# Kernel tuning notes

Measured on AMD Instinct MI355X. Metric: run time of the kernel, lower is better.

The kernel has to match this reference:

```python
"""Hybrid chunk-causal streaming-encoder block (DEPTH layers, adaLN-conditioned).

Each layer:
  1. adaLN: silu(c) -> (shift, scale, gate) for the mixer and channel-mixer sub-layers.
  2. Mixer sub-layer (Hymba-style parallel head groups). RMSNorm + modulate, then ONE combined
     input projection whose columns are partitioned between two head groups:
       A: short gated convolution  y_A = B * conv_w3(C * xa)  (8 heads x 64 channels)
       B: Griffin recurrent block  y_B = RG-LRU(conv_w4(xr)) * gelu(gr)  (8 heads x 64 channels)
     Each group output gets a per-head RMSNorm; the groups are concatenated and passed
     through ONE output projection, then added to the residual with the adaLN gate.
  3. Channel sub-layer: RMSNorm + modulate, PEER product-key retrieval over
     N_KEYS^2 single-neuron experts (8 heads, top-16), adaLN-gated residual add.
Final RMSNorm.

Inputs:  x (BATCH, SEQ, D_MODEL) f32, c (BATCH, D_MODEL) f32, per-layer parameters stacked
         along a leading DEPTH axis.
Output:  (BATCH, SEQ, D_MODEL).
Both token mixers are strictly causal per frame, which implies chunk-causality for CHUNK.
"""
import jax, jax.numpy as jnp
from jax import lax

D_MODEL = 1024
BATCH = 8
SEQ = 8192
DEPTH = 1


MIX_WIDTH = D_MODEL
CONV_W = MIX_WIDTH // 2
LRU_W = MIX_WIDTH - CONV_W
N_CONV_HEADS = 8
N_LRU_HEADS = 8
LRU_HD = LRU_W // N_LRU_HEADS
SHORT_CONV_K = 3
LRU_CONV_K = 4
LRU_C = 8.0
N_IN = 3 * CONV_W + 2 * LRU_W

PEER_HEADS = 8
PEER_TOPK = 16
N_KEYS = 128
N_EXPERTS = N_KEYS * N_KEYS
PEER_DK = 128
PEER_DK_HALF = PEER_DK // 2
PEER_BLOCK = 128

EPS = 1e-6


def rmsnorm(x, g):
    x32 = x.astype(jnp.float32)
    y = x32 * lax.rsqrt(jnp.mean(x32 * x32, axis=-1, keepdims=True) + EPS)
    return y.astype(x.dtype) * g


def head_rmsnorm(y, g, n_heads):
    b, s, w = y.shape
    yh = y.reshape(b, s, n_heads, w // n_heads).astype(jnp.float32)
    yh = yh * lax.rsqrt(jnp.mean(yh * yh, axis=-1, keepdims=True) + EPS)
    return yh.reshape(b, s, w).astype(y.dtype) * g


def modulate(h, shift, scale):
    return h * (1.0 + scale[:, None, :]) + shift[:, None, :]


def causal_dwconv(x, w):
    k_w = w.shape[0]
    s = x.shape[1]
    xp = jnp.pad(x, ((0, 0), (k_w - 1, 0), (0, 0)))
    out = xp[:, 0:s] * w[0]
    for k in range(1, k_w):
        out = out + xp[:, k:k + s] * w[k]
    return out


def rg_lru(xr, w_r, b_r, w_i, b_i, lam):
    b, s, _ = xr.shape
    xh = xr.reshape(b, s, N_LRU_HEADS, LRU_HD)
    r = jax.nn.sigmoid(jnp.einsum('bshi,hij->bshj', xh, w_r) + b_r).astype(jnp.float32)
    i = jax.nn.sigmoid(jnp.einsum('bshi,hij->bshj', xh, w_i) + b_i).astype(jnp.float32)
    log_a = -LRU_C * r * jax.nn.softplus(-lam.astype(jnp.float32))
    a = jnp.exp(log_a)
    u = jnp.sqrt(-jnp.expm1(2.0 * log_a)) * (i * xh.astype(jnp.float32))

    def combine(e1, e2):
        a1, b1 = e1
        a2, b2 = e2
        return a1 * a2, a2 * b1 + b2

    _, h = lax.associative_scan(combine, (a, u), axis=1)
    return h.reshape(b, s, LRU_W).astype(xr.dtype)


def peer(h, w_q, sub_keys, expert_u, expert_v):
    b, s, d = h.shape
    t = b * s
    hb = h.reshape(t // PEER_BLOCK, PEER_BLOCK, d)
    kk = PEER_TOPK * PEER_TOPK

    def block(xb):
        p = xb.shape[0]
        q = (xb @ w_q).reshape(p, PEER_HEADS, 2, PEER_DK_HALF)
        sc = jnp.einsum('phcd,hcnd->phcn', q, sub_keys).astype(jnp.float32)
        top_s, top_i = lax.top_k(sc, PEER_TOPK)
        cand_s = (top_s[:, :, 0, :, None] + top_s[:, :, 1, None, :]).reshape(p, PEER_HEADS, kk)
        cand_i = (top_i[:, :, 0, :, None] * N_KEYS + top_i[:, :, 1, None, :]).reshape(p, PEER_HEADS, kk)
        best_s, best_pos = lax.top_k(cand_s, PEER_TOPK)
        idx = jnp.take_along_axis(cand_i, best_pos, axis=-1)
        g = jax.nn.softmax(best_s, axis=-1)
        u_sel = expert_u[idx]
        act = jax.nn.gelu(jnp.einsum('phkd,pd->phk', u_sel, xb), approximate=False)
        coef = (g * act.astype(jnp.float32)).astype(xb.dtype)
        return jnp.einsum('phk,phkd->pd', coef, expert_v[idx])

    return lax.map(block, hb).reshape(b, s, d)


def setup_inputs(seed: int = 0) -> dict:
    key = jax.random.key(seed)
    ks = jax.random.split(key, 24)
    f32 = jnp.float32
    L = DEPTH

    def nrm(k, shape, scale):
        return jax.random.normal(k, shape, f32) * scale

    a8 = jax.random.uniform(ks[13], (L, N_LRU_HEADS, LRU_HD), f32, 0.9, 0.999)
    a_base = a8 ** (1.0 / LRU_C)
    lru_lambda = jnp.log(a_base) - jnp.log1p(-a_base)

    return {
        "x": nrm(ks[0], (BATCH, SEQ, D_MODEL), 1.0),
        "c": nrm(ks[1], (BATCH, D_MODEL), 1.0),
        "w_ada": nrm(ks[2], (L, D_MODEL, 6 * D_MODEL), 0.5 * D_MODEL ** -0.5),
        "b_ada": nrm(ks[3], (L, 6 * D_MODEL), 0.02),
        "norm1_g": 1.0 + nrm(ks[4], (L, D_MODEL), 0.02),
        "w_in": nrm(ks[5], (L, D_MODEL, N_IN), D_MODEL ** -0.5),
        "conv_a_w": nrm(ks[6], (L, SHORT_CONV_K, CONV_W), SHORT_CONV_K ** -0.5),
        "conv_b_w": nrm(ks[7], (L, LRU_CONV_K, LRU_W), LRU_CONV_K ** -0.5),
        "conv_b_b": nrm(ks[8], (L, LRU_W), 0.02),
        "w_r": nrm(ks[9], (L, N_LRU_HEADS, LRU_HD, LRU_HD), LRU_HD ** -0.5),
        "b_r": nrm(ks[10], (L, N_LRU_HEADS, LRU_HD), 0.02),
        "w_i": nrm(ks[11], (L, N_LRU_HEADS, LRU_HD, LRU_HD), LRU_HD ** -0.5),
        "b_i": nrm(ks[12], (L, N_LRU_HEADS, LRU_HD), 0.02),
        "lru_lambda": lru_lambda,
        "gn_a": 1.0 + nrm(ks[14], (L, CONV_W), 0.02),
        "gn_b": 1.0 + nrm(ks[15], (L, LRU_W), 0.02),
        "w_out": nrm(ks[16], (L, MIX_WIDTH, D_MODEL), MIX_WIDTH ** -0.5),
        "norm2_g": 1.0 + nrm(ks[17], (L, D_MODEL), 0.02),
        "w_q": nrm(ks[18], (L, D_MODEL, PEER_HEADS * PEER_DK), D_MODEL ** -0.5),
        "sub_keys": nrm(ks[19], (L, PEER_HEADS, 2, N_KEYS, PEER_DK_HALF), PEER_DK_HALF ** -0.5),
        "expert_u": nrm(ks[20], (L, N_EXPERTS, D_MODEL), D_MODEL ** -0.5),
        "expert_v": nrm(ks[21], (L, N_EXPERTS, D_MODEL), PEER_HEADS ** -0.5),
        "final_g": 1.0 + nrm(ks[22], (D_MODEL,), 0.02),
    }


def reference(x, c, w_ada, b_ada, norm1_g, w_in, conv_a_w, conv_b_w, conv_b_b,
              w_r, b_r, w_i, b_i, lru_lambda, gn_a, gn_b, w_out,
              norm2_g, w_q, sub_keys, expert_u, expert_v, final_g):
    c_act = jax.nn.silu(c)
    for l in range(DEPTH):
        ada = c_act @ w_ada[l] + b_ada[l]
        sh1, sc1, g1, sh2, sc2, g2 = jnp.split(ada, 6, axis=-1)

        h = modulate(rmsnorm(x, norm1_g[l]), sh1, sc1)
        z = h @ w_in[l]
        gate_b, gate_c, xa, xr, gr = jnp.split(
            z, [CONV_W, 2 * CONV_W, 3 * CONV_W, 3 * CONV_W + LRU_W], axis=-1)

        y_a = gate_b * causal_dwconv(gate_c * xa, conv_a_w[l])

        xr = causal_dwconv(xr, conv_b_w[l]) + conv_b_b[l]
        y_b = rg_lru(xr, w_r[l], b_r[l], w_i[l], b_i[l], lru_lambda[l]) * jax.nn.gelu(gr)

        y = jnp.concatenate([head_rmsnorm(y_a, gn_a[l], N_CONV_HEADS),
                             head_rmsnorm(y_b, gn_b[l], N_LRU_HEADS)], axis=-1) @ w_out[l]
        x = x + g1[:, None, :] * y

        h = modulate(rmsnorm(x, norm2_g[l]), sh2, sc2)
        x = x + g2[:, None, :] * peer(h, w_q[l], sub_keys[l], expert_u[l], expert_v[l])

    return rmsnorm(x, final_g)
```

## Files before the change

kernel.hip:

```cpp
#include <hip/hip_runtime.h>
#include <hip/hip_cooperative_groups.h>
#include <cstdio>
namespace cg = cooperative_groups;

#ifndef MULTI_LAUNCH
#define MULTI_LAUNCH 0
#endif

typedef unsigned short u16;
using bf16x8 = __attribute__((ext_vector_type(8))) short;
using f32x16 = __attribute__((ext_vector_type(16))) float;

#define DEV __device__ __forceinline__
DEV int tidx() { int t = threadIdx.x; asm volatile("" : "+v"(t)); return t; }

constexpr int NT = 512;
constexpr int T_ = 65536;
constexpr int LDS_PHASE = 73728;
constexpr int LDS_BYTES = LDS_PHASE + 16;
constexpr int LROW = 144;
constexpr int STAGE = 256 * LROW;

struct Params {
  const float *x, *c, *w_ada, *b_ada, *norm1_g, *w_in, *conv_a_w, *conv_b_w, *conv_b_b;
// ... 455 lines not shown
DEV void p5_gemm2(const Params& p, int item, char* smem) {
  const int mt = item >> 3, nt = item & 7;
  f32x16 acc[2][2] = {{zero16(), zero16()}, {zero16(), zero16()}};
  gemm_core256(p.ycat, p.WoutT, mt * 256, nt * 128, smem, acc);
  const float* sO = (const float*)smem;
  const int tid = tidx();
  const int b = (mt * 256) >> 13;
  const int row0 = tid >> 4, c8 = tid & 15;
  const float* gp = p.ada + b * 6144 + 2048 + nt * 128 + c8 * 8;
  const float4 g0 = *(const float4*)gp, g1 = *(const float4*)(gp + 4);
#pragma unroll
  for (int half = 0; half < 2; ++half) {
    const float* xp = p.x + (size_t)(mt * 256 + half * 128 + row0) * 1024 + nt * 128 + c8 * 8;
    u16* op = p.x1b + (size_t)(mt * 256 + half * 128 + row0) * 1024 + nt * 128 + c8 * 8;
    float4 xa0 = *(const float4*)xp, xb0 = *(const float4*)(xp + 4);
    float4 xa1 = *(const float4*)(xp + 32 * 1024), xb1 = *(const float4*)(xp + 32 * 1024 + 4);
    stage_acc256(smem, acc, half);
    const float4 xa2 = *(const float4*)(xp + 64 * 1024), xb2 = *(const float4*)(xp + 64 * 1024 + 4);
    const float4 xa3 = *(const float4*)(xp + 96 * 1024), xb3 = *(const float4*)(xp + 96 * 1024 + 4);
#define P5_OUT(I, XA, XB) {                                                                                         \
      const float4 a0 = *(const float4*)(sO + (row0 + 32 * I) * 132 + c8 * 8);                                       \
      const float4 a1 = *(const float4*)(sO + (row0 + 32 * I) * 132 + c8 * 8 + 4);                                   \
      *(uint4*)(op + (size_t)(32 * I) * 1024) =                                                                      \
          make_uint4(pack2(XA.x + g0.x * a0.x, XA.y + g0.y * a0.y), pack2(XA.z + g0.z * a0.z, XA.w + g0.w * a0.w),    \
                     pack2(XB.x + g1.x * a1.x, XB.y + g1.y * a1.y), pack2(XB.z + g1.z * a1.z, XB.w + g1.w * a1.w)); }
    P5_OUT(0, xa0, xb0) P5_OUT(1, xa1, xb1) P5_OUT(2, xa2, xb2) P5_OUT(3, xa3, xb3)
#undef P5_OUT
    __syncthreads();
  }
}

constexpr int P3_WOFF = 71008;
DEV void p3_stage_head(const Params& p, int h, char* smem) {
  float* sWt = (float*)(smem + P3_WOFF);
  const int tid = tidx();
  __syncthreads();
  for (int e = tid; e < 9 * 64; e += NT) {
    const int r = e >> 6, c = e & 63;
    float v;
    if (r < 3) v = p.conv_a_w[r * 512 + h * 64 + c];
    else if (r < 7) v = p.conv_b_w[(r - 3) * 512 + h * 64 + c];
    else if (r == 7) v = p.conv_b_b[h * 64 + c];
    else v = p.gn_a[h * 64 + c];
    sWt[e] = v;
  }
  __syncthreads();
}
DEV void p3_mixer1(const Params& p, int item, char* smem) {
  const int tid = tidx(), lane = tid & 63, w = tid >> 6;
  const int tile = item >> 3, h = item & 7;
  const int t0 = tile * 128;
  const int tb = t0 & 8191;
  const float* sWt = (const float*)(smem + P3_WOFF);
  const uint4 ld_gb0 = *(const uint4*)(p.z + ((size_t)t0 + (tid >> 2)) * 2560 + h * 64 + (tid & 3) * 16);
  const uint4 ld_gb1 = *(const uint4*)(p.z + ((size_t)t0 + (tid >> 2)) * 2560 + h * 64 + (tid & 3) * 16 + 8);
  const int hc_e = h * 64 + (w & 1) * 32 + (lane & 31);
  const float ld_br = p.b_r[hc_e], ld_bi = p.b_i[hc_e], ld_lam = p.lam[hc_e];
  float* sXr = (float*)smem;
  float* sCx = (float*)(smem + 131 * 68 * 4);
  for (int q = tid; q < 131 * 8; q += NT) {
    const int r = q >> 3, c8 = q & 7;
    float f[8];
    if (tb + r - 3 >= 0) {
      const uint4 v = *(const uint4*)(p.z + (size_t)(t0 + r - 3) * 2560 + 1536 + h * 64 + c8 * 8);
      unpack8(v, f);
    } else {
#pragma unroll
      for (int j = 0; j < 8; ++j) f[j] = 0.f;
    }
    *(float4*)(sXr + r * 68 + c8 * 8) = make_float4(f[0], f[1], f[2], f[3]);
    *(float4*)(sXr + r * 68 + c8 * 8 + 4) = make_float4(f[4], f[5], f[6], f[7]);
  }
  for (int q = tid; q < 130 * 8; q += NT) {
    const int r = q >> 3, c8 = q & 7;
    float f[8], g[8];
    if (tb + r - 2 >= 0) {
      const u16* zr = p.z + (size_t)(t0 + r - 2) * 2560 + h * 64 + c8 * 8;
      const uint4 v = *(const uint4*)(zr + 512);
      const uint4 v2 = *(const uint4*)(zr + 1024);
      unpack8(v, f); unpack8(v2, g);
#pragma unroll
      for (int j = 0; j < 8; ++j) f[j] *= g[j];
    } else {
#pragma unroll
      for (int j = 0; j < 8; ++j) f[j] = 0.f;
    }
    *(float4*)(sCx + r * 68 + c8 * 8) = make_float4(f[0], f[1], f[2], f[3]);
    *(float4*)(sCx + r * 68 + c8 * 8 + 4) = make_float4(f[4], f[5], f[6], f[7]);
  }
  __syncthreads();
  const int tl = tid >> 2, q4 = tid & 3;
  const size_t t = (size_t)t0 + tl;
  const int cb = h * 64 + q4 * 16;
  {
    float gb[16], ya[16];
    unpack8(ld_gb0, gb);
    unpack8(ld_gb1, gb + 8);
    float ss = 0.f;
#pragma unroll
    for (int c4 = 0; c4 < 4; ++c4) {
      const float4 w0 = *(const float4*)(sWt + 0 * 64 + q4 * 16 + c4 * 4);
      const float4 w1 = *(const float4*)(sWt + 1 * 64 + q4 * 16 + c4 * 4);
      const float4 w2 = *(const float4*)(sWt + 2 * 64 + q4 * 16 + c4 * 4);
      const float4 x0 = *(const float4*)(sCx + (tl + 0) * 68 + q4 * 16 + c4 * 4);
      const float4 x1 = *(const float4*)(sCx + (tl + 1) * 68 + q4 * 16 + c4 * 4);
      const float4 x2 = *(const float4*)(sCx + (tl + 2) * 68 + q4 * 16 + c4 * 4);
      ya[c4 * 4 + 0] = gb[c4 * 4 + 0] * (w0.x * x0.x + w1.x * x1.x + w2.x * x2.x);
      ya[c4 * 4 + 1] = gb[c4 * 4 + 1] * (w0.y * x0.y + w1.y * x1.y + w2.y * x2.y);
      ya[c4 * 4 + 2] = gb[c4 * 4 + 2] * (w0.z * x0.z + w1.z * x1.z + w2.z * x2.z);
      ya[c4 * 4 + 3] = gb[c4 * 4 + 3] * (w0.w * x0.w + w1.w * x1.w + w2.w * x2.w);
      asm volatile("" ::: "memory");
    }
#pragma unroll
    for (int c = 0; c < 16; ++c) ss += ya[c] * ya[c];
    ss += __shfl_xor(ss, 1, 64);
    ss += __shfl_xor(ss, 2, 64);
    const float rstd = rsqrtf(ss * (1.f / 64.f) + 1e-6f);
    unsigned o[8];
#pragma unroll
    for (int c2 = 0; c2 < 8; ++c2)
      o[c2] = pack2(ya[c2 * 2] * rstd * sWt[8 * 64 + q4 * 16 + c2 * 2], ya[c2 * 2 + 1] * rstd * sWt[8 * 64 + q4 * 16 + c2 * 2 + 1]);
    *(uint4*)(p.ycat + t * 1024 + cb) = make_uint4(o[0], o[1], o[2], o[3]);
    *(uint4*)(p.ycat + t * 1024 + cb + 8) = make_uint4(o[4], o[5], o[6], o[7]);
  }
  unsigned xp[8];
#pragma unroll
  for (int c4 = 0; c4 < 4; ++c4) {
    const float4 w0 = *(const float4*)(sWt + 3 * 64 + q4 * 16 + c4 * 4);
    const float4 w1 = *(const float4*)(sWt + 4 * 64 + q4 * 16 + c4 * 4);
    const float4 w2 = *(const float4*)(sWt + 5 * 64 + q4 * 16 + c4 * 4);
    const float4 w3 = *(const float4*)(sWt + 6 * 64 + q4 * 16 + c4 * 4);
    const float4 bb = *(const float4*)(sWt + 7 * 64 + q4 * 16 + c4 * 4);
    const float4 x0 = *(const float4*)(sXr + (tl + 0) * 68 + q4 * 16 + c4 * 4);
    const float4 x1 = *(const float4*)(sXr + (tl + 1) * 68 + q4 * 16 + c4 * 4);
    const float4 x2 = *(const float4*)(sXr + (tl + 2) * 68 + q4 * 16 + c4 * 4);
    const float4 x3 = *(const float4*)(sXr + (tl + 3) * 68 + q4 * 16 + c4 * 4);
    const float vx = w0.x * x0.x + w1.x * x1.x + w2.x * x2.x + w3.x * x3.x + bb.x;
    const float vy = w0.y * x0.y + w1.y * x1.y + w2.y * x2.y + w3.y * x3.y + bb.y;
    const float vz = w0.z * x0.z + w1.z * x1.z + w2.z * x2.z + w3.z * x3.z + bb.z;
    const float vw = w0.w * x0.w + w1.w * x1.w + w2.w * x2.w + w3.w * x3.w + bb.w;
    xp[c4 * 2] = pack2(vx, vy); xp[c4 * 2 + 1] = pack2(vz, vw);
    asm volatile("" ::: "memory");
  }
  __syncthreads();
  u16* sXp = (u16*)smem;
  *(uint4*)(smem + tl * 144 + q4 * 32) = make_uint4(xp[0], xp[1], xp[2], xp[3]);
  *(uint4*)(smem + tl * 144 + q4 * 32 + 16) = make_uint4(xp[4], xp[5], xp[6], xp[7]);
  __syncthreads();
  const int mt = w >> 1, nt = w & 1;
  f32x16 accR = zero16(), accI = zero16();
#pragma unroll
  for (int kk = 0; kk < 4; ++kk) {
    const bf16x8 a = *(const bf16x8*)(smem + (mt * 32 + (lane & 31)) * 144 + kk * 32 + (lane >> 5) * 16);
    const size_t fo = (size_t)((((h * 2 + nt) * 4 + kk) * 64 + lane)) * 8;
    const bf16x8 br = *(const bf16x8*)(p.WrF + fo);
    const bf16x8 bi = *(const bf16x8*)(p.WiF + fo);
    accR = mfma32(a, br, accR);
    accI = mfma32(a, bi, accI);
  }
  const int j = nt * 32 + (lane & 31);
  const int hc = h * 64 + j;
  float xv[16];
#pragma unroll
  for (int r = 0; r < 16; ++r) xv[r] = bf2f(sXp[(mt * 32 + crow(r, lane)) * 72 + j]);
  __syncthreads();
  float* sLa = (float*)smem;
  float* sU = (float*)(smem + 32768);
  {
    const float br_ = ld_br, bi_ = ld_bi;
    const float sp = log1pf(expf(-ld_lam));
#pragma unroll
    for (int r = 0; r < 16; ++r) {
      const int tl2 = mt * 32 + crow(r, lane);
      const float rr = sigm(accR[r] + br_);
      const float ii = sigm(accI[r] + bi_);
      const float la = -8.f * rr * sp;
      const float u = sqrtf(-expm1f(2.f * la)) * ii * xv[r];
      sLa[tl2 * 64 + j] = la;
      sU[tl2 * 64 + j] = u;
      asm volatile("" ::: "memory");
    }
  }
  __syncthreads();
  const int seg = tid >> 6, ch = tid & 63;
  float* sSegA = (float*)(smem + 65536);
  float* sSegH = sSegA + 512;
  {
    float cum = 0.f, hh = 0.f;
#pragma unroll 4
    for (int i = 0; i < 16; ++i) {
      const int ix = (seg * 16 + i) * 64 + ch;
      const float la = sLa[ix], u = sU[ix];
      hh = __expf(la) * hh + u;
      cum += la;
      sU[ix] = hh; sLa[ix] = cum;
    }
    sSegA[seg * 64 + ch] = cum; sSegH[seg * 64 + ch] = hh;
  }
  __syncthreads();
  {
    float cH = 0.f, cL = 0.f;
#pragma unroll
    for (int s2 = 0; s2 < 7; ++s2) {
      if (s2 < seg) {
        const float A = sSegA[s2 * 64 + ch];
        cH = __expf(A) * cH + sSegH[s2 * 64 + ch];
        cL += A;
      }
    }
#pragma unroll 2
    for (int i = 0; i < 16; ++i) {
      const int ix = (seg * 16 + i) * 64 + ch;
      const float cs = sLa[ix];
      const float lp = cs + cL;
      const float hl = sU[ix] + __expf(cs) * cH;
      const size_t go = (size_t)(t0 + seg * 16 + i) * 512 + h * 64 + ch;
      p.hloc[go] = f2bf(hl);
      p.logP[go] = f2bf(lp);
      if (seg == 7 && i == 15) {
        p.Hend[tile * 512 + h * 64 + ch] = hl;
        p.Pend[tile * 512 + h * 64 + ch] = lp;
      }
    }
  }
  __syncthreads();
}

DEV void p4_mixer2(const Params& p, int item, char* smem) {
  const int tid = tidx();
  const int tile = item >> 3, h = item & 7;
  const int t0 = tile * 128;
  const int b = tile >> 6, cidx = tile & 63;
  float* sSegA = (float*)smem;
  float* sSegH = sSegA + 512;
  float* sCarry = sSegH + 512;
  const int seg = tid >> 6, ch = tid & 63;
  const int tl = tid >> 2, q4 = tid & 3;
  const size_t t = (size_t)t0 + tl;
  const int cb = h * 64 + q4 * 16;
  const uint4 ld_h0 = *(const uint4*)(p.hloc + t * 512 + cb), ld_h1 = *(const uint4*)(p.hloc + t * 512 + cb + 8);
  const uint4 ld_p0 = *(const uint4*)(p.logP + t * 512 + cb), ld_p1 = *(const uint4*)(p.logP + t * 512 + cb + 8);
  const uint4 ld_g0 = *(const uint4*)(p.z + t * 2560 + 2048 + cb), ld_g1 = *(const uint4*)(p.z + t * 2560 + 2048 + cb + 8);
  {
    float A = 0.f, H = 0.f;
#pragma unroll
    for (int i = 0; i < 8; ++i) {
      const int c2 = seg * 8 + i;
      if (c2 < cidx) {
        const size_t o = (size_t)(b * 64 + c2) * 512 + h * 64 + ch;
        const float pl = p.Pend[o];
        H = __expf(pl) * H + p.Hend[o];
        A += pl;
      }
    }
    sSegA[seg * 64 + ch] = A; sSegH[seg * 64 + ch] = H;
  }
  __syncthreads();
  if (tid < 64) {
    float cH = 0.f;
#pragma unroll
    for (int s2 = 0; s2 < 8; ++s2) cH = __expf(sSegA[s2 * 64 + ch]) * cH + sSegH[s2 * 64 + ch];
    sCarry[ch] = cH;
  }
  __syncthreads();
  float hl[16], lp[16], gr[16], yb[16];
  unpack8(ld_h0, hl); unpack8(ld_h1, hl + 8);
  unpack8(ld_p0, lp); unpack8(ld_p1, lp + 8);
  unpack8(ld_g0, gr); unpack8(ld_g1, gr + 8);
  float ss = 0.f;
#pragma unroll
  for (int c = 0; c < 16; ++c) {
    const float hv = hl[c] + __expf(lp[c]) * sCarry[q4 * 16 + c];
    yb[c] = hv * gelu_tanh(gr[c]);
    ss += yb[c] * yb[c];
  }
  ss += __shfl_xor(ss, 1, 64);
  ss += __shfl_xor(ss, 2, 64);
  const float rstd = rsqrtf(ss * (1.f / 64.f) + 1e-6f);
  unsigned o[8];
#pragma unroll
  for (int c2 = 0; c2 < 8; ++c2)
    o[c2] = pack2(yb[c2 * 2] * rstd * p.gn_b[cb + c2 * 2], yb[c2 * 2 + 1] * rstd * p.gn_b[cb + c2 * 2 + 1]);
  *(uint4*)(p.ycat + t * 1024 + 512 + cb) = make_uint4(o[0], o[1], o[2], o[3]);
  *(uint4*)(p.ycat + t * 1024 + 512 + cb + 8) = make_uint4(o[4], o[5], o[6], o[7]);
  __syncthreads();
}

__constant__ unsigned FTAB[16] = {0x03020100u, 0x07060504u, 0x0B0A0908u, 0x0F0E0D0Cu, 0x13121110u, 0x17161514u, 0x23222120u, 0x33323130u,
                                  0x24424140u, 0x61605150u, 0x90807170u, 0xD0C0B0A0u, 0xFFFFF0E0u, 0xFFFFFFFFu, 0xFFFFFFFFu, 0xFFFFFFFFu};
DEV void p7_route(const Params& p, int item, char* smem) {
  const int tid = tidx(), lane = tid & 63, w = tid >> 6;
  const int mt = item >> 3, hh = item & 7;
  const int m0 = mt * 128;
  const int rg = lane >> 4, li = lane & 15;
  bf16x8 bkf[4];
#pragma unroll
  for (int kk = 0; kk < 4; ++kk)
    bkf[kk] = *(const bf16x8*)(p.keysF + (size_t)(((((hh * 2 + (w >> 2)) * 4 + (w & 3)) * 4 + kk) * 64 + lane)) * 8);
  const unsigned tabw = FTAB[li];
  f32x16 acc0 = zero16(), acc1 = zero16();
  gemm_core(p.h, p.WqT, m0, hh * 128, smem, acc0, acc1);
  u16* sQ = (u16*)smem;
  float* sS = (float*)(smem + 34816);
  unsigned* sTop = (unsigned*)(smem + 34816 + 33792);
  {
    const int wr = w >> 1, wc = w & 1;
#pragma unroll
    for (int r = 0; r < 16; ++r) {
      const int row = wr * 32 + crow(r, lane);
      sQ[row * 136 + wc * 64 + (lane & 31)] = f2bf(acc0[r]);
      sQ[row * 136 + wc * 64 + 32 + (lane & 31)] = f2bf(acc1[r]);
    }
  }
  __syncthreads();
#pragma unroll 1
  for (int chunk = 0; chunk < 4; ++chunk) {
    {
      const int c = w >> 2, nt = w & 3;
      f32x16 s = zero16();
#pragma unroll
      for (int kk = 0; kk < 4; ++kk) {
        const bf16x8 a = *(const bf16x8*)(smem + (chunk * 32 + (lane & 31)) * 272 +
                                          (c * 64 + kk * 16 + (lane >> 5) * 8) * 2);
        s = mfma32(a, bkf[kk], s);
      }
#pragma unroll
      for (int r = 0; r < 16; ++r) sS[(c * 32 + crow(r, lane)) * 132 + nt * 32 + (lane & 31)] = s[r];
    }
    __syncthreads();
    const int tokl = w * 4 + rg;
    unsigned res[2];
#pragma unroll
    for (int c = 0; c < 2; ++c) {
      unsigned k[8];
#pragma unroll
      for (int jj = 0; jj < 8; ++jj) {
        const float v = sS[(c * 32 + tokl) * 132 + li + 16 * jj];
        k[jj] = (sortable(v) & ~127u) | (unsigned)(li + 16 * jj);
      }
#define CE_(i, j) { const unsigned hi_ = max(k[i], k[j]), lo_ = min(k[i], k[j]); k[i] = hi_; k[j] = lo_; }
      CE_(0, 1) CE_(2, 3) CE_(4, 5) CE_(6, 7) CE_(0, 2) CE_(1, 3) CE_(4, 6) CE_(5, 7) CE_(1, 2) CE_(5, 6)
      CE_(0, 4) CE_(1, 5) CE_(2, 6) CE_(3, 7) CE_(2, 4) CE_(3, 5) CE_(1, 2) CE_(3, 4) CE_(5, 6)
#undef CE_
      unsigned r_ = 0;
#pragma unroll
      for (int it = 0; it < 16; ++it) {
        const unsigned m = row_max_u(k[0]);
        const bool win = (k[0] == m);
        r_ = (li == it) ? m : r_;
#pragma unroll
        for (int jj = 0; jj < 7; ++jj) k[jj] = win ? k[jj + 1] : k[jj];
        k[7] = win ? 0u : k[7];
      }
      res[c] = r_;
    }
    unsigned* tp = sTop + (w * 4 + rg) * 32;
    tp[li] = res[0];
    tp[16 + li] = res[1];
    __syncthreads();
    {
      unsigned ck[4];
#pragma unroll
      for (int j = 0; j < 4; ++j) {
        const unsigned code = (tabw >> (8 * j)) & 0xFFu;
        const float s0 = unsortable(tp[code >> 4] & ~127u);
        const float s1 = unsortable(tp[16 + (code & 15u)] & ~127u);
        const unsigned key = (sortable(s0 + s1) & ~255u) | code;
        ck[j] = (code == 0xFFu) ? 0u : key;
      }
#define CE4_(i, j) { const unsigned hi_ = max(ck[i], ck[j]), lo_ = min(ck[i], ck[j]); ck[i] = hi_; ck[j] = lo_; }
      CE4_(0, 1) CE4_(2, 3) CE4_(0, 2) CE4_(1, 3) CE4_(1, 2)
#undef CE4_
      unsigned r_ = 0;
#pragma unroll
      for (int it = 0; it < 16; ++it) {
        const unsigned m = row_max_u(ck[0]);
        const bool win = (ck[0] == m);
        r_ = (li == it) ? m : r_;
        ck[0] = win ? ck[1] : ck[0];
        ck[1] = win ? ck[2] : ck[1];
        ck[2] = win ? ck[3] : ck[2];
        ck[3] = win ? 0u : ck[3];
      }
      const int pos = r_ & 255;
      const int i0 = tp[pos >> 4] & 127, i1 = tp[16 + (pos & 15)] & 127;
      const float bs = unsortable(r_ & ~255u);
      const float mx = unsortable(row_max_u(r_) & ~255u);
      const float e = __expf(bs - mx);
      const float sum = row_sum_f(e);
      const size_t tg = (size_t)m0 + chunk * 32 + tokl;
      p.idx16[tg * 128 + hh * 16 + li] = (unsigned short)(i0 * 128 + i1);
      p.gsel[tg * 128 + hh * 16 + li] = e / sum;
    }
    __syncthreads();
  }
}

DEV void unpack_fp8x16(uint4 v, float* f) {
  typedef float f2_t __attribute__((ext_vector_type(2)));
  f2_t r;
  r = __builtin_amdgcn_cvt_pk_f32_fp8((int)v.x, false); f[0] = r.x; f[1] = r.y;
  r = __builtin_amdgcn_cvt_pk_f32_fp8((int)v.x, true);  f[2] = r.x; f[3] = r.y;
  r = __builtin_amdgcn_cvt_pk_f32_fp8((int)v.y, false); f[4] = r.x; f[5] = r.y;
  r = __builtin_amdgcn_cvt_pk_f32_fp8((int)v.y, true);  f[6] = r.x; f[7] = r.y;
  r = __builtin_amdgcn_cvt_pk_f32_fp8((int)v.z, false); f[8] = r.x; f[9] = r.y;
  r = __builtin_amdgcn_cvt_pk_f32_fp8((int)v.z, true);  f[10] = r.x; f[11] = r.y;
  r = __builtin_amdgcn_cvt_pk_f32_fp8((int)v.w, false); f[12] = r.x; f[13] = r.y;
  r = __builtin_amdgcn_cvt_pk_f32_fp8((int)v.w, true);  f[14] = r.x; f[15] = r.y;
}
typedef _Float16 h2_t __attribute__((ext_vector_type(2)));
DEV unsigned packh2(float a, float b) {
  h2_t v; v.x = (_Float16)a; v.y = (_Float16)b;
  return __builtin_bit_cast(unsigned, v);
}
DEV float sum8_f(float v) {
  v += __uint_as_float(dpp_u<0xB1>(__float_as_uint(v)));
  v += __uint_as_float(dpp_u<0x4E>(__float_as_uint(v)));
  v += __uint_as_float(dpp_u<0x141>(__float_as_uint(v)));
  return v;
}
DEV unsigned id_of(const unsigned* w, int i) { return (i & 1) ? (w[i >> 1] >> 16) : (w[i >> 1] & 0xFFFFu); }
DEV float half_of(const unsigned* w, int i) {
  const unsigned short b = (i & 1) ? (unsigned short)(w[i >> 1] >> 16) : (unsigned short)(w[i >> 1] & 0xFFFFu);
  return (float)__builtin_bit_cast(_Float16, b);
}
DEV void p8_udots_all(const Params& p) {
  const int tid = tidx(), lane = tid & 63, w = tid >> 6;
  const int es = lane >> 3, cl = lane & 7;
  const unsigned lo = cl * 16;
  const int n = 65536;
  int v = blockIdx.x;
  if (v >= n) return;
  unsigned idw[8];
  uint4 hq, rA[8];
  {
    const size_t t = (size_t)(v >> 3) * 8 + w;
    const uint4 i0 = *(const uint4*)(p.idx16 + t * 128 + es * 16);
    const uint4 i1 = *(const uint4*)(p.idx16 + t * 128 + es * 16 + 8);
    hq = *(const uint4*)(p.h8 + t * 1024 + (v & 7) * 128 + cl * 16);
    idw[0] = i0.x; idw[1] = i0.y; idw[2] = i0.z; idw[3] = i0.w; idw[4] = i1.x; idw[5] = i1.y; idw[6] = i1.z; idw[7] = i1.w;
    const unsigned char* ub0 = p.Ub + (size_t)(v & 7) * (16384 * 128);
#pragma unroll
    for (int i = 0; i < 8; ++i) rA[i] = *(const uint4*)(ub0 + (id_of(idw, i) * 128u + lo));
  }
#define U_ROW(RW, OUT)                                                                     \
  {                                                                                        \
    int isum = __builtin_amdgcn_sdot4((int)(RW).x, (int)hcur.x, 0, false);                 \
    isum = __builtin_amdgcn_sdot4((int)(RW).y, (int)hcur.y, isum, false);                  \
    isum = __builtin_amdgcn_sdot4((int)(RW).z, (int)hcur.z, isum, false);                  \
    isum = __builtin_amdgcn_sdot4((int)(RW).w, (int)hcur.w, isum, false);                  \
    unsigned us = (unsigned)isum;                                                          \
    us += dpp_u<0xB1>(us); us += dpp_u<0x4E>(us); us += dpp_u<0x141>(us);                  \
    asm volatile("" : "+v"(us));                                                           \
    OUT = (float)(int)us * (1.f / 256.f);                                                  \
    __builtin_amdgcn_sched_barrier(0);                                                     \
  }
#pragma unroll 1
  for (; v < n; v += gridDim.x) {
    const int x = v & 7;
    const size_t t = (size_t)(v >> 3) * 8 + w;
    const uint4 hcur = hq;
    const unsigned char* ub = p.Ub + (size_t)x * (16384 * 128);
    uint4 rB[8];
#pragma unroll
    for (int i = 0; i < 8; ++i) rB[i] = *(const uint4*)(ub + (id_of(idw, 8 + i) * 128u + lo));
    {
      const int vn = min(v + (int)gridDim.x, n - 8 + x);
      const size_t tn = (size_t)(vn >> 3) * 8 + w;
      const uint4 n0 = *(const uint4*)(p.idx16 + tn * 128 + es * 16);
      const uint4 n1 = *(const uint4*)(p.idx16 + tn * 128 + es * 16 + 8);
      hq = *(const uint4*)(p.h8 + tn * 1024 + x * 128 + cl * 16);
      idw[0] = n0.x; idw[1] = n0.y; idw[2] = n0.z; idw[3] = n0.w; idw[4] = n1.x; idw[5] = n1.y; idw[6] = n1.z; idw[7] = n1.w;
    }
    __builtin_amdgcn_sched_barrier(0);
    unsigned dp[8];
#pragma unroll
    for (int i2 = 0; i2 < 4; ++i2) {
      float d0, d1;
      U_ROW(rA[i2 * 2], d0)
      U_ROW(rA[i2 * 2 + 1], d1)
      dp[i2] = packh2(d0, d1);
    }
#pragma unroll
    for (int i = 0; i < 8; ++i) rA[i] = *(const uint4*)(ub + (id_of(idw, i) * 128u + lo));
    __builtin_amdgcn_sched_barrier(0);
#pragma unroll
    for (int i2 = 0; i2 < 4; ++i2) {
      float d0, d1;
      U_ROW(rB[i2 * 2], d0)
      U_ROW(rB[i2 * 2 + 1], d1)
      dp[4 + i2] = packh2(d0, d1);
    }
    if (cl == 0) {
      unsigned short* pp = p.Pd + (t * 8 + (size_t)x) * 128 + es * 16;
      *(uint4*)pp = make_uint4(dp[0], dp[1], dp[2], dp[3]);
      *(uint4*)(pp + 8) = make_uint4(dp[4], dp[5], dp[6], dp[7]);
    }
  }
#undef U_ROW
}
DEV void p8_coef(const Params& p, int item) {
  const int tid = tidx(), lane = tid & 63, w = tid >> 6;
  const size_t t0 = (size_t)item * 32 + w * 4;
  float s0[4], s1[4];
  unsigned iw[4];
  float2 gv[4];
#pragma unroll
  for (int k = 0; k < 4; ++k) {
    const size_t t = t0 + k;
    s0[k] = 0.f; s1[k] = 0.f;
#pragma unroll
    for (int x = 0; x < 8; ++x) {
      const unsigned pv = *(const unsigned*)(p.Pd + (t * 8 + (size_t)x) * 128 + lane * 2);
      s0[k] += half_of(&pv, 0); s1[k] += half_of(&pv, 1);
    }
    iw[k] = *(const unsigned*)(p.idx16 + t * 128 + lane * 2);
    gv[k] = *(const float2*)(p.gsel + t * 128 + lane * 2);
  }
#pragma unroll
  for (int k = 0; k < 4; ++k) {
    const size_t t = t0 + k;
    const unsigned ia = iw[k] & 0xFFFFu, ib = iw[k] >> 16;
    const float hs = 256.f * p.hS[t];
    const float d0 = s0[k] * p.uS[ia] * hs, d1 = s1[k] * p.uS[ib] * hs;
    const float a0 = 0.5f * d0 * (1.f + erff(d0 * 0.7071067811865476f));
    const float a1 = 0.5f * d1 * (1.f + erff(d1 * 0.7071067811865476f));
    *(unsigned*)(p.coef16 + t * 128 + lane * 2) = packh2(1024.f * gv[k].x * a0 * p.vS[ia], 1024.f * gv[k].y * a1 * p.vS[ib]);
  }
}
DEV void p8_vacc_all(const Params& p, char* smem) {
  const int tid = tidx(), lane = tid & 63, w = tid >> 6;
  const int es = lane >> 3, cl = lane & 7;
  const unsigned lo = cl * 16;
  const int n = 65536;
  int v = blockIdx.x;
  if (v >= n) return;
  unsigned idw[8];
  uint4 rA[8];
  {
    const size_t t = (size_t)(v >> 3) * 8 + w;
    const uint4 i0 = *(const uint4*)(p.idx16 + t * 128 + es * 16);
    const uint4 i1 = *(const uint4*)(p.idx16 + t * 128 + es * 16 + 8);
    idw[0] = i0.x; idw[1] = i0.y; idw[2] = i0.z; idw[3] = i0.w; idw[4] = i1.x; idw[5] = i1.y; idw[6] = i1.z; idw[7] = i1.w;
    const unsigned char* vb0 = p.Vb + (size_t)(v & 7) * (16384 * 128);
#pragma unroll
    for (int i = 0; i < 8; ++i) rA[i] = *(const uint4*)(vb0 + (id_of(idw, i) * 128u + lo));
  }
#define V_CONSUME(RW, I)                                                                                   \
  {                                                                                                        \
    const h2_t cpair = __builtin_bit_cast(h2_t, cw[(I) >> 1]);                                             \
    h2_t cf2;                                                                                              \
    cf2.x = ((I) & 1) ? cpair.y : cpair.x; cf2.y = cf2.x;                                                  \
    const unsigned wds[4] = {(RW).x, (RW).y, (RW).z, (RW).w};                                              \
    _Pragma("unroll") for (int d4 = 0; d4 < 4; ++d4) {                                                     \
      const h2_t v0 = __builtin_amdgcn_cvt_scalef32_pk_f16_fp8(wds[d4], 1.0f, false);                      \
      const h2_t v1 = __builtin_amdgcn_cvt_scalef32_pk_f16_fp8(wds[d4], 1.0f, true);                       \
      acc2[d4 * 2] = cf2 * v0 + acc2[d4 * 2];                                                              \
      acc2[d4 * 2 + 1] = cf2 * v1 + acc2[d4 * 2 + 1];                                                      \
    }                                                                                                      \
    asm volatile("" : "+v"(acc2[0]), "+v"(acc2[1]), "+v"(acc2[2]), "+v"(acc2[3]), "+v"(acc2[4]), "+v"(acc2[5]), "+v"(acc2[6]), "+v"(acc2[7])); \
    __builtin_amdgcn_sched_barrier(0);                                                                     \
  }
#pragma unroll 1
  for (; v < n; v += gridDim.x) {
    const int x = v & 7;
    const size_t t = (size_t)(v >> 3) * 8 + w;
    const uint4 c0 = *(const uint4*)(p.coef16 + t * 128 + es * 16);
    const uint4 c1 = *(const uint4*)(p.coef16 + t * 128 + es * 16 + 8);
    const unsigned cw[8] = {c0.x, c0.y, c0.z, c0.w, c1.x, c1.y, c1.z, c1.w};
    const unsigned char* vb = p.Vb + (size_t)x * (16384 * 128);
    uint4 rB[8];
#pragma unroll
    for (int i = 0; i < 8; ++i) rB[i] = *(const uint4*)(vb + (id_of(idw, 8 + i) * 128u + lo));
    const int vn = min(v + (int)gridDim.x, n - 8 + x);
    const size_t tn = (size_t)(vn >> 3) * 8 + w;
    {
      const uint4 n0 = *(const uint4*)(p.idx16 + tn * 128 + es * 16);
      const uint4 n1 = *(const uint4*)(p.idx16 + tn * 128 + es * 16 + 8);
      idw[0] = n0.x; idw[1] = n0.y; idw[2] = n0.z; idw[3] = n0.w; idw[4] = n1.x; idw[5] = n1.y; idw[6] = n1.z; idw[7] = n1.w;
    }
    __builtin_amdgcn_sched_barrier(0);
    h2_t acc2[8];
#pragma unroll
    for (int j = 0; j < 8; ++j) { acc2[j].x = (_Float16)0.f; acc2[j].y = (_Float16)0.f; }
    const int b = (int)(t >> 13);
    const int col = x * 128 + lane * 2;
#pragma unroll
    for (int i = 0; i < 8; ++i) V_CONSUME(rA[i], i)
#pragma unroll
    for (int i = 0; i < 8; ++i) rA[i] = *(const uint4*)(vb + (id_of(idw, i) * 128u + lo));
    __builtin_amdgcn_sched_barrier(0);
#pragma unroll
    for (int i = 0; i < 8; ++i) V_CONSUME(rB[i], 8 + i)
    const float2 gv = *(const float2*)(p.ada + b * 6144 + 5120 + col);
    const unsigned xw = *(const unsigned*)(p.x1b + t * 1024 + col);
    unsigned* sWh = (unsigned*)smem + w * (8 * 68);
    *(uint4*)(sWh + es * 68 + cl * 8) = make_uint4(__builtin_bit_cast(unsigned, acc2[0]), __builtin_bit_cast(unsigned, acc2[1]),
                                                   __builtin_bit_cast(unsigned, acc2[2]), __builtin_bit_cast(unsigned, acc2[3]));
    *(uint4*)(sWh + es * 68 + cl * 8 + 4) = make_uint4(__builtin_bit_cast(unsigned, acc2[4]), __builtin_bit_cast(unsigned, acc2[5]),
                                                       __builtin_bit_cast(unsigned, acc2[6]), __builtin_bit_cast(unsigned, acc2[7]));
    __builtin_amdgcn_fence(__ATOMIC_RELEASE, "wavefront");
    __builtin_amdgcn_wave_barrier();
    __builtin_amdgcn_fence(__ATOMIC_ACQUIRE, "wavefront");
    h2_t hsum = __builtin_bit_cast(h2_t, sWh[lane]);
#pragma unroll
    for (int e2 = 1; e2 < 8; ++e2) hsum = hsum + __builtin_bit_cast(h2_t, sWh[e2 * 68 + lane]);
    const float o0 = (float)hsum.x, o1 = (float)hsum.y;
    __builtin_amdgcn_fence(__ATOMIC_RELEASE, "wavefront");
    __builtin_amdgcn_wave_barrier();
    const float2 xv = make_float2(__uint_as_float(xw << 16), __uint_as_float(xw & 0xFFFF0000u));
    float2 o;
    o.x = xv.x + gv.x * (o0 * (1.f / 1024.f)); o.y = xv.y + gv.y * (o1 * (1.f / 1024.f));
    *(unsigned*)(p.x2b + t * 1024 + col) = pack2(o.x, o.y);
  }
#undef V_CONSUME
}
DEV void p8_final(const Params& p, int item) {
  const int tid = tidx(), lane = tid & 63, w = tid >> 6;
  const size_t t0 = (size_t)item * 32 + w * 4;
  float4 fg[4];
#pragma unroll
  for (int i = 0; i < 4; ++i) fg[i] = *(const float4*)(p.final_g + i * 256 + lane * 4);
  uint2 r2[4][4];
#pragma unroll
  for (int k = 0; k < 4; ++k)
#pragma unroll
    for (int i = 0; i < 4; ++i) r2[k][i] = *(const uint2*)(p.x2b + (t0 + k) * 1024 + i * 256 + lane * 4);
#pragma unroll
  for (int k = 0; k < 4; ++k) {
    const size_t t = t0 + k;
    float xv[16];
    float ss = 0.f;
#pragma unroll
    for (int i = 0; i < 4; ++i) {
      xv[i * 4 + 0] = __uint_as_float(r2[k][i].x << 16); xv[i * 4 + 1] = __uint_as_float(r2[k][i].x & 0xFFFF0000u);
      xv[i * 4 + 2] = __uint_as_float(r2[k][i].y << 16); xv[i * 4 + 3] = __uint_as_float(r2[k][i].y & 0xFFFF0000u);
      ss += xv[i * 4] * xv[i * 4] + xv[i * 4 + 1] * xv[i * 4 + 1] + xv[i * 4 + 2] * xv[i * 4 + 2] + xv[i * 4 + 3] * xv[i * 4 + 3];
    }
    ss = wave_allsum(ss);
    const float r = rsqrtf(ss * (1.f / 1024.f) + 1e-6f);
#pragma unroll
    for (int i = 0; i < 4; ++i)
      *(float4*)(p.out + t * 1024 + i * 256 + lane * 4) =
          make_float4(xv[i * 4] * r * fg[i].x, xv[i * 4 + 1] * r * fg[i].y, xv[i * 4 + 2] * r * fg[i].z, xv[i * 4 + 3] * r * fg[i].w);
  }
}

#define XB_TMO      128
#define XB_XCNT(j)  (256  + 64 * (j))
#define XB_XSUB(j)  (1280 + 64 * (j))
#define XB_XGEN(j)  (2304 + 64 * (j))
#define XB_TOP      3328
#define XB_TOPGEN   3392
#define XCD_BAR_WORDS 3456
#define XB_SPIN_CAP (1u << 22)
#define LAS __attribute__((address_space(3)))
DEV unsigned xb_ld(unsigned* p)              { return __hip_atomic_load(p, __ATOMIC_RELAXED, __HIP_MEMORY_SCOPE_AGENT); }
DEV unsigned xb_add(unsigned* p, unsigned v) { return __hip_atomic_fetch_add(p, v, __ATOMIC_RELAXED, __HIP_MEMORY_SCOPE_AGENT); }
DEV unsigned xb_xcc_id() { return (unsigned)__builtin_amdgcn_s_getreg((3 << 11) | 20) & 0xFu; }
#define XB_SPIN(cond, bar) do { unsigned _sp = 0; while (cond) { __builtin_amdgcn_s_sleep(1); \
    if ((++_sp & 255u) == 0u) { if (xb_ld(&(bar)[XB_TMO])) break; if (_sp > XB_SPIN_CAP) { atomicAdd(&(bar)[XB_TMO], 1u); break; } } } } while (0)
struct XcdBarrier { unsigned* bar; unsigned x; volatile LAS unsigned* st; };
DEV XcdBarrier xcd_barrier_post(unsigned* bar, volatile LAS unsigned* st) {
  XcdBarrier b; b.bar = bar; b.x = xb_xcc_id(); b.st = st;
  if (threadIdx.x == 0) (void)xb_add(&bar[XB_XCNT(b.x)], 1u);
  return b;
}
DEV void xcd_barrier_complete(unsigned* bar, unsigned x, unsigned& nloc, unsigned& nx) {
  const unsigned G = gridDim.x * gridDim.y * gridDim.z;
  unsigned sum, cnt, mine, sp = 0u;
  for (;;) {
    sum = 0u; cnt = 0u; mine = 0u;
#pragma unroll
    for (unsigned j = 0; j < 16; ++j) { const unsigned c = xb_ld(&bar[XB_XCNT(j)]); sum += c; cnt += (c > 0u) ? 1u : 0u; mine = (j == x) ? c : mine; }
    if (sum == G) break;
    __builtin_amdgcn_s_sleep(1);
    if ((++sp & 255u) == 0u) { if (xb_ld(&bar[XB_TMO])) break; if (sp > XB_SPIN_CAP) { atomicAdd(&bar[XB_TMO], 1u); break; } }
  }
  nloc = mine > 0u ? mine : 1u; nx = cnt > 0u ? cnt : 1u;
}
DEV void xcd_barrier(const XcdBarrier& b) {
  asm volatile("s_waitcnt vmcnt(0)" ::: "memory");
  __syncthreads();
  if (threadIdx.x == 0) {
    unsigned* bar = b.bar;
    __builtin_amdgcn_s_waitcnt(0);
    unsigned nloc = b.st[0], nx = b.st[1];
    if (nloc == 0u) { xcd_barrier_complete(bar, b.x, nloc, nx); b.st[0] = nloc; b.st[1] = nx; }
    const unsigned old = xb_add(&bar[XB_XSUB(b.x)], 1u);
    const unsigned gen = old / nloc;
    if (old + 1u == (gen + 1u) * nloc) {
      __builtin_amdgcn_fence(__ATOMIC_RELEASE, "agent");
      asm volatile("s_waitcnt vmcnt(0)" ::: "memory");
      const unsigned og = xb_add(&bar[XB_TOP], 1u);
      const unsigned tg = og / nx;
      if (og + 1u == (tg + 1u) * nx) xb_add(&bar[XB_TOPGEN], 1u);
      else XB_SPIN(xb_ld(&bar[XB_TOPGEN]) == tg, bar);
      __builtin_amdgcn_fence(__ATOMIC_ACQUIRE, "agent");
      xb_add(&bar[XB_XGEN(b.x)], 1u);
      asm volatile("s_waitcnt vmcnt(0)" ::: "memory");
    } else {
      XB_SPIN(xb_ld(&bar[XB_XGEN(b.x)]) == gen, bar);
      __builtin_amdgcn_fence(__ATOMIC_ACQUIRE, "agent");
      asm volatile("s_waitcnt vmcnt(0)" ::: "memory");
    }
  }
  __syncthreads();
}

DEV int xcd_swz(int v, int n) { return (v & 7) * (n >> 3) + (v >> 3); }

template <int PH> DEV void run_phase(const Params& p, char* smem) {
  if (PH == 3) {
    int hcur = -1;
#pragma unroll 1
    for (int v = blockIdx.x; v < 4096; v += gridDim.x) {
      const int h = v & 7;
      if (h != hcur) { p3_stage_head(p, h, smem); hcur = h; }
      p3_mixer1(p, v, smem);
    }
    return;
  }
  if (PH == 2 || PH == 5 || PH == 7) {
    if (blockIdx.x >= (gridDim.x >> 1)) {
#pragma unroll 1
      for (int i_ = 0; i_ < 6; ++i_) __builtin_amdgcn_s_sleep(100);
    }
  }
  if (PH == 8) { p8_udots_all(p); return; }
  if (PH == 10) { p8_vacc_all(p, smem); return; }
  constexpr int n = PH == 0 ? P0_ITEMS : PH == 1 ? 1024 : PH == 2 ? 5120 : PH == 3 ? 4096 : PH == 4 ? 4096
                  : PH == 5 ? 2048 : PH == 6 ? 1024 : PH == 7 ? 4096 : PH == 8 ? 65536 : PH == 9 ? 2048
                  : PH == 10 ? 65536 : 2048;
  for (int v = blockIdx.x; v < n; v += gridDim.x) {
    if (PH == 0) phase0(p, v, smem);
    else if (PH == 1) p_norm_mod<false>(p.x, p.norm1_g, p.ada, 0, 1024, p.h, nullptr, nullptr, v);
    else if (PH == 2) p2_gemm1(p, xcd_swz(v, n), smem);
    else if (PH == 3) p3_mixer1(p, v, smem);
    else if (PH == 4) p4_mixer2(p, v, smem);
    else if (PH == 5) p5_gemm2(p, xcd_swz(v, n), smem);
    else if (PH == 6) p_norm_mod<true>(p.x1b, p.norm2_g, p.ada, 3072, 4096, p.h, p.h8, p.hS, v);
    else if (PH == 7) p7_route(p, xcd_swz(v, n), smem);
    else if (PH == 9) p8_coef(p, v);
    else p8_final(p, v);
  }
}

#if MULTI_LAUNCH
template <int PH> __global__ void __launch_bounds__(NT) k_phase(Params p) {
  extern __shared__ __attribute__((aligned(16))) char smem[];
  run_phase<PH>(p, smem);
}
#else
__global__ void __launch_bounds__(NT, 4) mega(Params p) {
  extern __shared__ __attribute__((aligned(16))) char smem[];
  cg::grid_group grid = cg::this_grid();
  volatile LAS unsigned* xst = (volatile LAS unsigned*)(smem + LDS_PHASE);
  if (threadIdx.x < 2) xst[threadIdx.x] = 0u;
  __syncthreads();
  const XcdBarrier xb = xcd_barrier_post(p.bar, xst);
  if (p.reps < 0) grid.sync();
#ifndef PROBE_PH
#define PROBE_PH -1
#endif
#define RUNPH(K, SYNC)                                                        \
  for (int r_ = 0; r_ < ((PROBE_PH == K) ? p.reps : 1); ++r_) {              \
    run_phase<K>(p, smem);                                                    \
    if (SYNC || PROBE_PH == K) xcd_barrier(xb);                               \
  }
  RUNPH(0, 1) RUNPH(1, 1) RUNPH(2, 1) RUNPH(3, 1) RUNPH(4, 1) RUNPH(5, 1) RUNPH(6, 1) RUNPH(7, 1) RUNPH(8, 1) RUNPH(9, 1) RUNPH(10, 1) RUNPH(11, 0)
}
#endif

extern "C" void kernel_launch(void* const* d_in, const int* in_sizes, int n_in, void* d_out, int out_size,
                              void* d_ws, size_t ws_size, hipStream_t stream) {
  Params p{};
  const float* const* in = (const float* const*)d_in;
  p.x = in[0]; p.c = in[1]; p.w_ada = in[2]; p.b_ada = in[3]; p.norm1_g = in[4]; p.w_in = in[5];
  p.conv_a_w = in[6]; p.conv_b_w = in[7]; p.conv_b_b = in[8]; p.w_r = in[9]; p.b_r = in[10];
  p.w_i = in[11]; p.b_i = in[12]; p.lam = in[13]; p.gn_a = in[14]; p.gn_b = in[15]; p.w_out = in[16];
  p.norm2_g = in[17]; p.w_q = in[18]; p.sub_keys = in[19]; p.expert_u = in[20]; p.expert_v = in[21];
  p.final_g = in[22];
  p.out = (float*)d_out;
  char* ws = (char*)d_ws;
  size_t off = 0;
  auto alloc = [&](size_t bytes) { void* r = ws + off; off += (bytes + 255) & ~(size_t)255; return r; };
  p.ada = (float*)alloc(8 * 6144 * 4);
  p.WinT = (u16*)alloc((size_t)2560 * 1024 * 2);
  p.WoutT = (u16*)alloc((size_t)1024 * 1024 * 2);
  p.WqT = (u16*)alloc((size_t)1024 * 1024 * 2);
  p.keysF = (u16*)alloc(131072 * 2);
  p.WrF = (u16*)alloc(32768 * 2);
  p.WiF = (u16*)alloc(32768 * 2);
  p.Ub = (unsigned char*)alloc((size_t)16384 * 1024);
  p.Vb = (unsigned char*)alloc((size_t)16384 * 1024);
  p.uS = (float*)alloc(16384 * 4);
  p.vS = (float*)alloc(16384 * 4);
  p.h = (u16*)alloc((size_t)T_ * 1024 * 2);
  p.z = (u16*)alloc((size_t)T_ * 2560 * 2);
  p.ycat = (u16*)alloc((size_t)T_ * 1024 * 2);
  p.hloc = (u16*)alloc((size_t)T_ * 512 * 2);
  p.logP = (u16*)alloc((size_t)T_ * 512 * 2);
// ... 37 lines not shown
```

Baseline: 2.963 ms.

## Simplify PEER U-dot gather pipeline and pad route score LDS rows

The expert-U dot kernel used to software-pipeline its gathers: half of the next iteration's expert rows were prefetched while the current ones were being computed. It now issues all 16 gathered rows per iteration at once, with only the indices and query prefetched one iteration ahead. This lowers register pressure and code complexity but gives up overlap of the row gathers with the dot-product work. Separately, the routing kernel's score tile row stride in LDS goes from 132 to 136 floats, moving the top-k buffer accordingly, to change the bank-access pattern.

```diff
diff --git a/kernel.hip b/kernel.hip
--- a/kernel.hip
+++ b/kernel.hip
@@ -781,7 +781,7 @@
   gemm_core(p.h, p.WqT, m0, hh * 128, smem, acc0, acc1);
   u16* sQ = (u16*)smem;
   float* sS = (float*)(smem + 34816);
-  unsigned* sTop = (unsigned*)(smem + 34816 + 33792);
+  unsigned* sTop = (unsigned*)(smem + 34816 + 34816);
   {
     const int wr = w >> 1, wc = w & 1;
 #pragma unroll
@@ -804,7 +804,7 @@
         s = mfma32(a, bkf[kk], s);
       }
 #pragma unroll
-      for (int r = 0; r < 16; ++r) sS[(c * 32 + crow(r, lane)) * 132 + nt * 32 + (lane & 31)] = s[r];
+      for (int r = 0; r < 16; ++r) sS[(c * 32 + crow(r, lane)) * 136 + nt * 32 + (lane & 31)] = s[r];
     }
     __syncthreads();
     const int tokl = w * 4 + rg;
@@ -814,7 +814,7 @@
       unsigned k[8];
 #pragma unroll
       for (int jj = 0; jj < 8; ++jj) {
-        const float v = sS[(c * 32 + tokl) * 132 + li + 16 * jj];
+        const float v = sS[(c * 32 + tokl) * 136 + li + 16 * jj];
         k[jj] = (sortable(v) & ~127u) | (unsigned)(li + 16 * jj);
       }
 #define CE_(i, j) { const unsigned hi_ = max(k[i], k[j]), lo_ = min(k[i], k[j]); k[i] = hi_; k[j] = lo_; }
@@ -910,65 +910,49 @@
   const int n = 65536;
   int v = blockIdx.x;
   if (v >= n) return;
-  unsigned idw[8];
-  uint4 hq, rA[8];
+  uint4 i0, i1, hq;
   {
     const size_t t = (size_t)(v >> 3) * 8 + w;
-    const uint4 i0 = *(const uint4*)(p.idx16 + t * 128 + es * 16);
-    const uint4 i1 = *(const uint4*)(p.idx16 + t * 128 + es * 16 + 8);
+    i0 = *(const uint4*)(p.idx16 + t * 128 + es * 16);
+    i1 = *(const uint4*)(p.idx16 + t * 128 + es * 16 + 8);
     hq = *(const uint4*)(p.h8 + t * 1024 + (v & 7) * 128 + cl * 16);
-    idw[0] = i0.x; idw[1] = i0.y; idw[2] = i0.z; idw[3] = i0.w; idw[4] = i1.x; idw[5] = i1.y; idw[6] = i1.z; idw[7] = i1.w;
-    const unsigned char* ub0 = p.Ub + (size_t)(v & 7) * (16384 * 128);
-#pragma unroll
-    for (int i = 0; i < 8; ++i) rA[i] = *(const uint4*)(ub0 + (id_of(idw, i) * 128u + lo));
-  }
-#define U_ROW(RW, OUT)                                                                     \
-  {                                                                                        \
-    int isum = __builtin_amdgcn_sdot4((int)(RW).x, (int)hcur.x, 0, false);                 \
-    isum = __builtin_amdgcn_sdot4((int)(RW).y, (int)hcur.y, isum, false);                  \
-    isum = __builtin_amdgcn_sdot4((int)(RW).z, (int)hcur.z, isum, false);                  \
-    isum = __builtin_amdgcn_sdot4((int)(RW).w, (int)hcur.w, isum, false);                  \
-    unsigned us = (unsigned)isum;                                                          \
-    us += dpp_u<0xB1>(us); us += dpp_u<0x4E>(us); us += dpp_u<0x141>(us);                  \
-    asm volatile("" : "+v"(us));                                                           \
-    OUT = (float)(int)us * (1.f / 256.f);                                                  \
-    __builtin_amdgcn_sched_barrier(0);                                                     \
   }
 #pragma unroll 1
   for (; v < n; v += gridDim.x) {
     const int x = v & 7;
     const size_t t = (size_t)(v >> 3) * 8 + w;
+    const unsigned idw[8] = {i0.x, i0.y, i0.z, i0.w, i1.x, i1.y, i1.z, i1.w};
     const uint4 hcur = hq;
     const unsigned char* ub = p.Ub + (size_t)x * (16384 * 128);
-    uint4 rB[8];
-#pragma unroll
-    for (int i = 0; i < 8; ++i) rB[i] = *(const uint4*)(ub + (id_of(idw, 8 + i) * 128u + lo));
+    uint4 raw[16];
+#pragma unroll
+    for (int i = 0; i < 16; ++i) raw[i] = *(const uint4*)(ub + (id_of(idw, i) * 128u + lo));
     {
       const int vn = min(v + (int)gridDim.x, n - 8 + x);
       const size_t tn = (size_t)(vn >> 3) * 8 + w;
-      const uint4 n0 = *(const uint4*)(p.idx16 + tn * 128 + es * 16);
-      const uint4 n1 = *(const uint4*)(p.idx16 + tn * 128 + es * 16 + 8);
+      i0 = *(const uint4*)(p.idx16 + tn * 128 + es * 16);
+      i1 = *(const uint4*)(p.idx16 + tn * 128 + es * 16 + 8);
       hq = *(const uint4*)(p.h8 + tn * 1024 + x * 128 + cl * 16);
-      idw[0] = n0.x; idw[1] = n0.y; idw[2] = n0.z; idw[3] = n0.w; idw[4] = n1.x; idw[5] = n1.y; idw[6] = n1.z; idw[7] = n1.w;
     }
     __builtin_amdgcn_sched_barrier(0);
     unsigned dp[8];
 #pragma unroll
-    for (int i2 = 0; i2 < 4; ++i2) {
-      float d0, d1;
-      U_ROW(rA[i2 * 2], d0)
-      U_ROW(rA[i2 * 2 + 1], d1)
-      dp[i2] = packh2(d0, d1);
-    }
-#pragma unroll
-    for (int i = 0; i < 8; ++i) rA[i] = *(const uint4*)(ub + (id_of(idw, i) * 128u + lo));
-    __builtin_amdgcn_sched_barrier(0);
-#pragma unroll
-    for (int i2 = 0; i2 < 4; ++i2) {
-      float d0, d1;
-      U_ROW(rB[i2 * 2], d0)
-      U_ROW(rB[i2 * 2 + 1], d1)
-      dp[4 + i2] = packh2(d0, d1);
+    for (int i2 = 0; i2 < 8; ++i2) {
+      float dd[2];
+#pragma unroll
+      for (int k = 0; k < 2; ++k) {
+        const uint4 rw = raw[i2 * 2 + k];
+        int isum = __builtin_amdgcn_sdot4((int)rw.x, (int)hcur.x, 0, false);
+        isum = __builtin_amdgcn_sdot4((int)rw.y, (int)hcur.y, isum, false);
+        isum = __builtin_amdgcn_sdot4((int)rw.z, (int)hcur.z, isum, false);
+        isum = __builtin_amdgcn_sdot4((int)rw.w, (int)hcur.w, isum, false);
+        unsigned us = (unsigned)isum;
+        us += dpp_u<0xB1>(us); us += dpp_u<0x4E>(us); us += dpp_u<0x141>(us);
+        asm volatile("" : "+v"(us));
+        dd[k] = (float)(int)us * (1.f / 256.f);
+        __builtin_amdgcn_sched_barrier(0);
+      }
+      dp[i2] = packh2(dd[0], dd[1]);
     }
     if (cl == 0) {
       unsigned short* pp = p.Pd + (t * 8 + (size_t)x) * 128 + es * 16;
@@ -976,7 +960,6 @@
       *(uint4*)(pp + 8) = make_uint4(dp[4], dp[5], dp[6], dp[7]);
     }
   }
-#undef U_ROW
 }
 DEV void p8_coef(const Params& p, int item) {
   const int tid = tidx(), lane = tid & 63, w = tid >> 6;
```

After: 2.958 ms. No clear change (-0.2%).
